# Kernel tuning notes

Measured on AMD Instinct MI355X. Metric: run time of the kernel, lower is better.

## Reference

```python
import math
import jax, jax.numpy as jnp
from jax import lax

D_MODEL = 1024
BATCH = 16
SEQ = 2048
DEPTH = 2
DEC_BATCH = 8
DEC_SEQ = 2048

HY_WIDTH = D_MODEL // 2
HY_ORDER = 2
FILT_EMB = 33
FILT_BANDS = (FILT_EMB - 1) // 2
FILT_HIDDEN = 64
DECAY_TARGET = 1e-2
FAST_DECAY_PCT = 0.3
SLOW_DECAY_PCT = 1.5
N_DIR = 2
HEAD_DIM = 64
N_Q_HEADS = (D_MODEL // 2) // HEAD_DIM
N_KV_HEADS = 2
GQA_GROUP = N_Q_HEADS // N_KV_HEADS
WINDOW = 128
BLOCK = 128
ROPE_THETA = 10000.0
ATTN_WIDTH = N_Q_HEADS * HEAD_DIM
KV_WIDTH = N_KV_HEADS * HEAD_DIM
HY_COLS = (HY_ORDER + 1) * HY_WIDTH
IN_COLS = HY_COLS + ATTN_WIDTH + 2 * KV_WIDTH + 2 * D_MODEL
SPLITS = (HY_COLS, HY_COLS + ATTN_WIDTH, HY_COLS + ATTN_WIDTH + KV_WIDTH,
          HY_COLS + ATTN_WIDTH + 2 * KV_WIDTH, HY_COLS + ATTN_WIDTH + 2 * KV_WIDTH + D_MODEL)
PEER_HEADS = 8
N_KEYS = 128
N_EXPERTS = N_KEYS * N_KEYS
PEER_TOPK = 16
PEER_QDIM = 256
PEER_HALF = PEER_QDIM // 2
PEER_CHUNK = 128
EPS = 1e-6


def rmsnorm(x, gain):
    x32 = x.astype(jnp.float32)
    y = x32 * lax.rsqrt(jnp.mean(x32 * x32, axis=-1, keepdims=True) + EPS)
    return y.astype(x.dtype) * gain


def rope(x):
    L = x.shape[1]
    inv = ROPE_THETA ** (-jnp.arange(0, HEAD_DIM, 2, dtype=jnp.float32) / HEAD_DIM)
    ang = jnp.arange(L, dtype=jnp.float32)[:, None] * inv[None, :]
    cos = jnp.cos(ang)[None, :, None, :]
    sin = jnp.sin(ang)[None, :, None, :]
    x32 = x.astype(jnp.float32)
    x1, x2 = x32[..., :HEAD_DIM // 2], x32[..., HEAD_DIM // 2:]
    return jnp.concatenate([x1 * cos - x2 * sin, x2 * cos + x1 * sin], axis=-1).astype(x.dtype)


def implicit_filters(L, w1, b1, freq, w2, b2, w3):
    f32 = jnp.float32
    t = jnp.linspace(0.0, 1.0, L, dtype=f32)[:, None]
    w = 2.0 * math.pi * jnp.arange(L, dtype=f32)[:, None] / L
    bands = jnp.linspace(1e-4, FILT_BANDS - 1, FILT_BANDS, dtype=f32)[None, :]
    z = jnp.concatenate([t, jnp.cos(bands * w), -jnp.sin(bands * w)], axis=-1)
    fr = freq.astype(f32)
    a = jnp.sin(fr * (z @ w1.astype(f32) + b1.astype(f32)))
    a = jnp.sin(fr * (a @ w2.astype(f32) + b2.astype(f32)))
    hf = (a @ w3.astype(f32)).reshape(L, HY_ORDER, N_DIR, HY_WIDTH)
    max_decay = math.log(DECAY_TARGET) / FAST_DECAY_PCT
    min_decay = math.log(DECAY_TARGET) / SLOW_DECAY_PCT
    deltas = jnp.linspace(min_decay, max_decay, HY_WIDTH, dtype=f32)
    hf = hf * jnp.exp(-t * jnp.abs(deltas))[:, None, None, :]
    h_full = jnp.concatenate([hf[:, :, 0], jnp.zeros((1, HY_ORDER, HY_WIDTH), f32), hf[:0:-1, :, 1]], axis=0)
    return jnp.fft.rfft(h_full, axis=0)


def fftconv(u, Hf, bias):
    L = u.shape[1]
    u32 = u.astype(jnp.float32)
    U = jnp.fft.rfft(u32, n=2 * L, axis=1)
    y = jnp.fft.irfft(U * Hf[None], n=2 * L, axis=1)[:, :L]
    return (y + u32 * bias.astype(jnp.float32)).astype(u.dtype)


def window_attention(q, k, v, sink):
    B, L = q.shape[0], q.shape[1]
    nb = L // BLOCK
    qb = q.reshape(B, nb, BLOCK, N_KV_HEADS, GQA_GROUP, HEAD_DIM)
    pad = ((0, 0), (BLOCK, BLOCK), (0, 0), (0, 0))
    kp = jnp.pad(k, pad).reshape(B, nb + 2, BLOCK, N_KV_HEADS, HEAD_DIM)
    vp = jnp.pad(v, pad).reshape(B, nb + 2, BLOCK, N_KV_HEADS, HEAD_DIM)
    kb = jnp.concatenate([kp[:, :-2], kp[:, 1:-1], kp[:, 2:]], axis=2)
    vb = jnp.concatenate([vp[:, :-2], vp[:, 1:-1], vp[:, 2:]], axis=2)
    s = jnp.einsum('bnqkgd,bnjkd->bnkgqj', qb, kb).astype(jnp.float32) * (HEAD_DIM ** -0.5)
    blk = jnp.arange(nb)[:, None, None] * BLOCK
    qpos = blk + jnp.arange(BLOCK)[None, :, None]
    kpos = blk - BLOCK + jnp.arange(3 * BLOCK)[None, None, :]
    valid = (jnp.abs(kpos - qpos) <= WINDOW) & (kpos >= 0) & (kpos < L)
    s = jnp.where(valid[None, :, None, None], s, -jnp.inf)
    sk = sink.astype(jnp.float32).reshape(N_KV_HEADS, GQA_GROUP)[None, None, :, :, None, None]
    m = jnp.maximum(jnp.max(s, axis=-1, keepdims=True), sk)
    p = jnp.exp(s - m)
    p = p / (jnp.sum(p, axis=-1, keepdims=True) + jnp.exp(sk - m))
    o = jnp.einsum('bnkgqj,bnjkd->bnqkgd', p.astype(v.dtype), vb)
    return o.reshape(B, L, ATTN_WIDTH)


def token_mixer(h, w_in, conv_w, conv_b, f_w1, f_b1, f_freq, f_w2, f_b2, f_w3, f_bias,
                q_gain, k_gain, sink, w_pa, w_pb, w_out):
    B, L, _ = h.shape
    z = h @ w_in
    hy, q, k, v, ga, gb = jnp.split(z, SPLITS, axis=-1)
    hp = jnp.pad(hy, ((0, 0), (1, 1), (0, 0)))
    hy = hp[:, :-2] * conv_w[0] + hp[:, 1:-1] * conv_w[1] + hp[:, 2:] * conv_w[2] + conv_b
    v0, x1, x2 = jnp.split(hy, HY_ORDER + 1, axis=-1)
    Hf = implicit_filters(L, f_w1, f_b1, f_freq, f_w2, f_b2, f_w3)
    zz = x1 * fftconv(v0, Hf[:, 0], f_bias[0])
    ya = x2 * fftconv(zz, Hf[:, 1], f_bias[1])
    q = rope(rmsnorm(q.reshape(B, L, N_Q_HEADS, HEAD_DIM), q_gain))
    k = rope(rmsnorm(k.reshape(B, L, N_KV_HEADS, HEAD_DIM), k_gain))
    v = v.reshape(B, L, N_KV_HEADS, HEAD_DIM)
    yb = window_attention(q, k, v, sink)
    merged = jax.nn.sigmoid(ga) * (ya @ w_pa) + jax.nn.sigmoid(gb) * (yb @ w_pb)
    return merged @ w_out


def peer(h, wq, k1, k2, u_tab, v_tab):
    B, L, D = h.shape
    T = B * L
    ht = h.reshape(T, D)
    q = (ht @ wq).reshape(T, PEER_HEADS, PEER_QDIM)
    s1 = jnp.einsum('thd,nd->thn', q[..., :PEER_HALF], k1).astype(jnp.float32)
    s2 = jnp.einsum('thd,nd->thn', q[..., PEER_HALF:], k2).astype(jnp.float32)
    v1, i1 = lax.top_k(s1, PEER_TOPK)
    v2, i2 = lax.top_k(s2, PEER_TOPK)
    cand = (v1[..., :, None] + v2[..., None, :]).reshape(T, PEER_HEADS, PEER_TOPK * PEER_TOPK)
    vs, ic = lax.top_k(cand, PEER_TOPK)
    e1 = jnp.take_along_axis(i1, ic // PEER_TOPK, axis=-1)
    e2 = jnp.take_along_axis(i2, ic % PEER_TOPK, axis=-1)
    idx = e1 * N_KEYS + e2
    g = jax.nn.softmax(vs, axis=-1).astype(h.dtype)
    nc = T // PEER_CHUNK

    def chunk(args):
        xc, ec, gc = args
        a = jnp.einsum('td,thkd->thk', xc, u_tab[ec])
        w = gc * jax.nn.gelu(a, approximate=False)
        return jnp.einsum('thk,thkd->td', w, v_tab[ec])

    y = lax.map(chunk, (ht.reshape(nc, PEER_CHUNK, D),
                        idx.reshape(nc, PEER_CHUNK, PEER_HEADS, PEER_TOPK),
                        g.reshape(nc, PEER_CHUNK, PEER_HEADS, PEER_TOPK)))
    return y.reshape(B, L, D)


def trunk(x, c, w_mod, b_mod, g_norm1, g_norm2, w_in, conv_w, conv_b, f_w1, f_b1, f_freq, f_w2, f_b2, f_w3,
          f_bias, q_gain, k_gain, sink, w_pa, w_pb, w_out, peer_wq, peer_k1, peer_k2, peer_u, peer_v):
    for l in range(DEPTH):
        mod = jax.nn.silu(c) @ w_mod[l] + b_mod[l]
        sh1, sc1, gt1, sh2, sc2, gt2 = [m[:, None, :] for m in jnp.split(mod, 6, axis=-1)]
        h = rmsnorm(x, g_norm1[l]) * (1.0 + sc1) + sh1
        x = x + gt1 * token_mixer(h, w_in[l], conv_w[l], conv_b[l], f_w1[l], f_b1[l], f_freq[l], f_w2[l],
                                  f_b2[l], f_w3[l], f_bias[l], q_gain[l], k_gain[l], sink[l],
                                  w_pa[l], w_pb[l], w_out[l])
        h = rmsnorm(x, g_norm2[l]) * (1.0 + sc2) + sh2
        x = x + gt2 * peer(h, peer_wq[l], peer_k1[l], peer_k2[l], peer_u[l], peer_v[l])
    return x


def setup_inputs(seed: int = 0) -> dict:
    key = jax.random.key(seed)
    ks = iter(jax.random.split(key, 32))
    f32 = jnp.float32

    def nrm(shape, scale):
        return jax.random.normal(next(ks), shape, f32) * scale

    def gain(shape):
        return 1.0 + nrm(shape, 0.02)

    D = D_MODEL
    return {
        'x_prompt': nrm((BATCH, SEQ, D), 1.0),
        'x_sample': nrm((DEC_BATCH, DEC_SEQ, D), 1.0),
        'c_prompt': nrm((BATCH, D), 1.0),
        'c_sample': nrm((DEC_BATCH, D), 1.0),
        'w_mod': nrm((DEPTH, D, 6 * D), 0.5 * D ** -0.5),
        'b_mod': nrm((DEPTH, 6 * D), 0.02),
        'g_norm1': gain((DEPTH, D)),
        'g_norm2': gain((DEPTH, D)),
        'w_in': nrm((DEPTH, D, IN_COLS), D ** -0.5),
        'conv_w': nrm((DEPTH, 3, HY_COLS), 3 ** -0.5),
        'conv_b': nrm((DEPTH, HY_COLS), 0.02),
        'f_w1': nrm((DEPTH, FILT_EMB, FILT_HIDDEN), FILT_EMB ** -0.5),
        'f_b1': nrm((DEPTH, FILT_HIDDEN), 0.02),
        'f_freq': gain((DEPTH, FILT_HIDDEN)),
        'f_w2': nrm((DEPTH, FILT_HIDDEN, FILT_HIDDEN), FILT_HIDDEN ** -0.5),
        'f_b2': nrm((DEPTH, FILT_HIDDEN), 0.02),
        'f_w3': nrm((DEPTH, FILT_HIDDEN, HY_ORDER * N_DIR * HY_WIDTH), 0.02),
        'f_bias': nrm((DEPTH, HY_ORDER, HY_WIDTH), 0.5),
        'q_gain': gain((DEPTH, HEAD_DIM)),
        'k_gain': gain((DEPTH, HEAD_DIM)),
        'sink': nrm((DEPTH, N_Q_HEADS), 0.5),
        'w_pa': nrm((DEPTH, HY_WIDTH, D), HY_WIDTH ** -0.5),
        'w_pb': nrm((DEPTH, ATTN_WIDTH, D), ATTN_WIDTH ** -0.5),
        'w_out': nrm((DEPTH, D, D), D ** -0.5),
        'peer_wq': nrm((DEPTH, D, PEER_HEADS * PEER_QDIM), D ** -0.5),
        'peer_k1': nrm((DEPTH, N_KEYS, PEER_HALF), PEER_HALF ** -0.5),
        'peer_k2': nrm((DEPTH, N_KEYS, PEER_HALF), PEER_HALF ** -0.5),
        'peer_u': nrm((DEPTH, N_EXPERTS, D), D ** -0.5),
        'peer_v': nrm((DEPTH, N_EXPERTS, D), PEER_HEADS ** -0.5),
    }


def reference(x_prompt, x_sample, c_prompt, c_sample, w_mod, b_mod, g_norm1, g_norm2, w_in, conv_w, conv_b,
              f_w1, f_b1, f_freq, f_w2, f_b2, f_w3, f_bias, q_gain, k_gain, sink, w_pa, w_pb, w_out,
              peer_wq, peer_k1, peer_k2, peer_u, peer_v):
    y_prompt = trunk(x_prompt, c_prompt, w_mod, b_mod, g_norm1, g_norm2, w_in, conv_w, conv_b, f_w1, f_b1,
                     f_freq, f_w2, f_b2, f_w3, f_bias, q_gain, k_gain, sink, w_pa, w_pb, w_out,
                     peer_wq, peer_k1, peer_k2, peer_u, peer_v)
    y_sample = trunk(x_sample, c_sample, w_mod, b_mod, g_norm1, g_norm2, w_in, conv_w, conv_b, f_w1, f_b1,
                     f_freq, f_w2, f_b2, f_w3, f_bias, q_gain, k_gain, sink, w_pa, w_pb, w_out,
                     peer_wq, peer_k1, peer_k2, peer_u, peer_v)
    return (y_prompt, y_sample)
```

## Files before the change

kernel.hip:

```cpp
#include <hip/hip_runtime.h>
#include <hip/hip_bf16.h>
#include <hip/hip_cooperative_groups.h>
#include <cstdio>
#include <cstdint>
namespace cg = cooperative_groups;

typedef unsigned short bf16_t;
using bf16x8 = __attribute__((ext_vector_type(8))) short;
using f32x16 = __attribute__((ext_vector_type(16))) float;

constexpr int DM = 1024;
constexpr int NB = 24;
constexpr int SEQ = 2048;
constexpr int NTOK = NB * SEQ;
constexpr int NBP = 16;
constexpr int INC = 4352;
constexpr int HYC = 1536;
constexpr int HYW = 512;
constexpr int QKVC = 768;
constexpr int TM = 192;
constexpr int NTILE = NTOK / TM;
constexpr int NTHR = 512;
constexpr int NEXP = 16384;
constexpr int SMEM_BYTES = 155648;
constexpr int I_TOK = 384;
constexpr int I_NJ = NTOK / I_TOK;
constexpr int I_TW = I_TOK / 8;
#ifndef REP_DE
#define REP_DE 1
#endif
#ifndef REP_C
#define REP_C 1
#endif
#ifndef REP_G
#define REP_G 1
#endif
#ifndef REP_I1
#define REP_I1 1
#endif
#ifndef REP_P0
#define REP_P0 1
#endif

struct Params {
  const float *x_prompt, *x_sample, *c_prompt, *c_sample, *w_mod, *b_mod, *g1, *g2, *w_in, *conv_w, *conv_b;
  const float *f_w1, *f_b1, *f_freq, *f_w2, *f_b2, *f_w3, *f_bias, *q_gain, *k_gain, *sink, *w_pa, *w_pb, *w_out;
  const float *peer_wq, *peer_k1, *peer_k2, *peer_u, *peer_v;
  float* out;
  bf16_t *WinT, *WpaT, *WpbT, *WoutT, *WcT, *Gf, *zT, *zqkv, *yaT, *yb, *hbuf, *merged, *yatok;
  unsigned char *tabU8, *tabV8;
  unsigned short* pidx;
  bf16_t* wbuf;
  float *pg, *pgu, *mod, *rope, *sclU, *sclV, *apart;
  unsigned* wq;
};

__device__ __forceinline__ float bf2f(bf16_t v) { return __uint_as_float(((unsigned)v) << 16); }
__device__ __forceinline__ bf16_t f2bf(float f) {
  unsigned u = __float_as_uint(f);
  u += 0x7FFFu + ((u >> 16) & 1u);
  return (bf16_t)(u >> 16);
}
__device__ __forceinline__ unsigned pack2(float a, float b) { return (unsigned)f2bf(a) | ((unsigned)f2bf(b) << 16); }
__device__ __forceinline__ float lo2f(unsigned u) { return __uint_as_float(u << 16); }
__device__ __forceinline__ float hi2f(unsigned u) { return __uint_as_float(u & 0xFFFF0000u); }

__device__ __forceinline__ int otid() { int t = threadIdx.x; asm volatile("" : "+v"(t)); return t; }
__device__ __forceinline__ int osgpr(int x) { asm volatile("" : "+s"(x)); return x; }
__device__ __forceinline__ void lds_barrier() { asm volatile("s_waitcnt lgkmcnt(0)\n\ts_barrier" ::: "memory"); }
__device__ __forceinline__ float wave_sum(float v) {
#pragma unroll
  for (int m = 32; m >= 1; m >>= 1) v += __shfl_xor(v, m, 64);
  return v;
}

__device__ __forceinline__ const float* xrow_in(const Params& p, int tok) {
  return (tok < NBP * SEQ) ? (p.x_prompt + (size_t)tok * DM) : (p.x_sample + (size_t)(tok - NBP * SEQ) * DM);
}
__device__ __forceinline__ const float* crow(const Params& p, int b) {
  return (b < NBP) ? (p.c_prompt + (size_t)b * DM) : (p.c_sample + (size_t)(b - NBP) * DM);
}

__device__ __forceinline__ void glds16(const bf16_t* g, char* l) {
  __builtin_amdgcn_global_load_lds((const __attribute__((address_space(1))) void*)g, (__attribute__((address_space(3))) void*)l, 16, 0, 0);
}
template <int NT>
__device__ __forceinline__ void gemm_core2(const bf16_t* __restrict__ A, int lda, const bf16_t* __restrict__ B, int ldb,
                                           int K, char* lds, f32x16 (&acc)[3][NT]) {
  constexpr int BROWS = 128 * NT;
  constexpr int STAGE = (192 + BROWS) * 128;
  const int tid = otid();
  const int lane = tid & 63, w = tid >> 6;
  const int wm = w >> 2, wn = w & 3;
#pragma unroll
  for (int i = 0; i < 3; ++i)
#pragma unroll
    for (int n = 0; n < NT; ++n)
#pragma unroll
      for (int j = 0; j < 16; ++j) acc[i][n][j] = 0.f;
  const int lr = lane >> 3, lc = lane & 7;
  const bf16_t* pa[3];
  const bf16_t* pb[2 * NT];
#pragma unroll
  for (int i = 0; i < 3; ++i) {
    const int row = (w + 8 * i) * 8 + lr;
    pa[i] = A + (size_t)row * lda + ((lc ^ ((row >> 1) & 7)) * 8);
  }
#pragma unroll
  for (int i = 0; i < 2 * NT; ++i) {
    const int row = (w + 8 * i) * 8 + lr;
    pb[i] = B + (size_t)row * ldb + ((lc ^ ((row >> 1) & 7)) * 8);
  }
  const int nk = K >> 6;
  lds_barrier();
  {
#pragma unroll
    for (int i = 0; i < 3; ++i) glds16(pa[i], lds + (w + 8 * i) * 1024);
#pragma unroll
    for (int i = 0; i < 2 * NT; ++i) glds16(pb[i], lds + 192 * 128 + (w + 8 * i) * 1024);
  }
  asm volatile("s_waitcnt vmcnt(0)" ::: "memory");
  __syncthreads();
  const int fr = lane & 31, hh = lane >> 5;
  int aoff[3], akey[3], boff[NT], bkey[NT];
#pragma unroll
  for (int mi = 0; mi < 3; ++mi) { const int r = wm * 96 + mi * 32 + fr; aoff[mi] = r * 128; akey[mi] = (r >> 1) & 7; }
#pragma unroll
  for (int ni = 0; ni < NT; ++ni) { const int r = wn * 32 * NT + ni * 32 + fr; boff[ni] = 192 * 128 + r * 128; bkey[ni] = (r >> 1) & 7; }
#pragma unroll 1
  for (int kt = 0; kt < nk; ++kt) {
    if (kt + 1 < nk) {
      char* sb = lds + ((kt + 1) & 1) * STAGE;
      const int ko = (kt + 1) << 6;
#pragma unroll
      for (int i = 0; i < 3; ++i) glds16(pa[i] + ko, sb + (w + 8 * i) * 1024);
#pragma unroll
      for (int i = 0; i < 2 * NT; ++i) glds16(pb[i] + ko, sb + 192 * 128 + (w + 8 * i) * 1024);
    }
    const char* st = lds + (kt & 1) * STAGE;
    bf16x8 afr[2][3], bfr[2][NT];
#pragma unroll
    for (int ni = 0; ni < NT; ++ni) bfr[0][ni] = *(const bf16x8*)(st + boff[ni] + ((hh ^ bkey[ni]) << 4));
#pragma unroll
    for (int mi = 0; mi < 3; ++mi) afr[0][mi] = *(const bf16x8*)(st + aoff[mi] + ((hh ^ akey[mi]) << 4));
#pragma unroll
    for (int kk = 0; kk < 4; ++kk) {
      const int cur = kk & 1, nxt = cur ^ 1;
      if (kk < 3) {
        const int kc = 2 * (kk + 1) + hh;
#pragma unroll
        for (int ni = 0; ni < NT; ++ni) bfr[nxt][ni] = *(const bf16x8*)(st + boff[ni] + ((kc ^ bkey[ni]) << 4));
#pragma unroll
        for (int mi = 0; mi < 3; ++mi) afr[nxt][mi] = *(const bf16x8*)(st + aoff[mi] + ((kc ^ akey[mi]) << 4));
      }
      __builtin_amdgcn_sched_barrier(0);
#pragma unroll
      for (int mi = 0; mi < 3; ++mi)
#pragma unroll
        for (int ni = 0; ni < NT; ++ni) acc[mi][ni] = __builtin_amdgcn_mfma_f32_32x32x16_bf16(afr[cur][mi], bfr[cur][ni], acc[mi][ni], 0, 0, 0);
      __builtin_amdgcn_sched_barrier(0);
    }
    asm volatile("s_waitcnt vmcnt(0)" ::: "memory");
    __syncthreads();
  }
}
template <int MODE>
__device__ __forceinline__ void gemm_f1(const bf16_t* __restrict__ A0, const bf16_t* __restrict__ A1, int lda,
                                        const bf16_t* __restrict__ B0, const bf16_t* __restrict__ B1, int ldb,
                                        char* lds, f32x16 (&acc)[3][2]) {
  constexpr int STAGE = (192 + 256) * 128;
  const int tid = otid();
  const int lane = tid & 63, w = tid >> 6;
  const int wm = w >> 2, wn = w & 3;
#pragma unroll
  for (int i = 0; i < 3; ++i)
#pragma unroll
    for (int n = 0; n < 2; ++n)
#pragma unroll
      for (int j = 0; j < 16; ++j) acc[i][n][j] = 0.f;
  const int lr = lane >> 3, lc = lane & 7;
  const bool hi = (w >= 4);
  int aofs[3];
  const bf16_t* pb[4];
#pragma unroll
  for (int i = 0; i < 3; ++i) {
    const int row = (w + 8 * i) * 8 + lr;
    aofs[i] = row * lda + ((lc ^ ((row >> 1) & 7)) * 8);
  }
#pragma unroll
  for (int i = 0; i < 4; ++i) {
    const int rb = (w + 8 * i) * 8 + lr;
    const int srow = i * 32 + (w & 3) * 8 + lr;
    pb[i] = (hi ? B1 : B0) + (size_t)srow * ldb + ((lc ^ ((rb >> 1) & 7)) * 8);
  }
  constexpr int NK = 16;
  auto issue = [&](int kt) {
    char* sb = lds + (kt & 1) * STAGE;
    const bf16_t* Ab = (MODE == 2 && kt >= 8) ? A1 : A0;
    const int ka = (MODE == 2) ? ((kt & 7) << 6) : (kt << 6);
#pragma unroll
    for (int i = 0; i < 3; ++i) glds16(Ab + aofs[i] + ka, sb + (w + 8 * i) * 1024);
    if (MODE == 1 || ((kt >= 8) == hi)) {
#pragma unroll
      for (int i = 0; i < 4; ++i) glds16(pb[i] + ka, sb + 192 * 128 + (w + 8 * i) * 1024);
    }
  };
// ... 737 lines not shown
#pragma unroll
    for (int i = 0; i < 4; ++i) {
      int pk = __builtin_amdgcn_cvt_pk_fp8_f32(v[rr][i].x * scale, v[rr][i].y * scale, 0, false);
      pk = __builtin_amdgcn_cvt_pk_fp8_f32(v[rr][i].z * scale, v[rr][i].w * scale, pk, true);
      const int x = 2 * i + (lane >> 5);
      *(int*)(dst + ((size_t)x * NEXP + e) * 128 + (lane & 31) * 4) = pk;
    }
    if (lane == 0) sc[e] = (mx > 0.f) ? mx * (1.f / 440.f) : 1.f;
  }
}

constexpr int DE_N_HY = 512, DE_N_AT = 768, DE_N_TB = 1024;
__device__ void phase_de(const Params& p, int l, char* smem) {
  const int total = DE_N_HY + DE_N_AT + DE_N_TB + (l == 0 ? P0B_TOTAL : 0);
  for (int it = next_item(p.wq + 100 + l, smem); it < total; it = next_item(p.wq + 100 + l, smem)) {
    if (it < DE_N_HY) hyena_item(p, l, it, smem);
    else if (it < DE_N_HY + DE_N_AT) attn_item(p, l, it - DE_N_HY, smem);
    else if (it < DE_N_HY + DE_N_AT + DE_N_TB) table_item(p, l, it - DE_N_HY - DE_N_AT);
    else p0b_item(p, it - DE_N_HY - DE_N_AT - DE_N_TB, smem);
  }
}

__device__ void phase_f(const Params& p, int tile, int l, bool from_inputs, char* smem) {
  const int tid = otid();
  const int tok0 = tile * TM;
#pragma unroll 4
  for (int e = tid; e < TM * 64; e += NTHR) {
    const int r = e % TM, cg8 = e / TM;
    const int tok = tok0 + r, b = tok >> 11, sq = tok & 2047;
    const bf16_t* src = p.yaT + ((size_t)b * HYW + cg8 * 8) * SEQ + sq;
    uint4 o;
    o.x = (unsigned)src[0] | ((unsigned)src[SEQ] << 16);
    o.y = (unsigned)src[2 * SEQ] | ((unsigned)src[3 * SEQ] << 16);
    o.z = (unsigned)src[4 * SEQ] | ((unsigned)src[5 * SEQ] << 16);
    o.w = (unsigned)src[6 * SEQ] | ((unsigned)src[7 * SEQ] << 16);
    *(uint4*)(p.yatok + (size_t)tok * HYW + cg8 * 8) = o;
  }
  __syncthreads();
  const bf16_t* Ah = p.hbuf + (size_t)tok0 * DM;
  const bf16_t* Aya = p.yatok + (size_t)tok0 * HYW;
  const bf16_t* Ayb = p.yb + (size_t)tok0 * HYW;
  const bf16_t* Win = p.WinT + (size_t)l * INC * DM;
  const bf16_t* Wpa = p.WpaT + (size_t)l * DM * HYW;
  const bf16_t* Wpb = p.WpbT + (size_t)l * DM * HYW;
  float* ct = (float*)smem;
  f32x16 acc[3][2];
  unsigned sgp[3][2][8];
#pragma unroll 1
  for (int nc = 0; nc < 8; ++nc) {
    gemm_f1<1>(Ah, Ah, DM, Win + (size_t)(2304 + nc * 128) * DM, Win + (size_t)(3328 + nc * 128) * DM, DM, smem, acc);
#pragma unroll
    for (int mi = 0; mi < 3; ++mi)
#pragma unroll
      for (int ni = 0; ni < 2; ++ni)
#pragma unroll
        for (int q = 0; q < 8; ++q)
          sgp[mi][ni][q] = pack2(__builtin_amdgcn_rcpf(1.f + __expf(-acc[mi][ni][2 * q])), __builtin_amdgcn_rcpf(1.f + __expf(-acc[mi][ni][2 * q + 1])));
    gemm_f1<2>(Aya, Ayb, HYW, Wpa + (size_t)(nc * 128) * HYW, Wpb + (size_t)(nc * 128) * HYW, HYW, smem, acc);
    {
      const int tid_ = otid(); const int lane = tid_ & 63, w = tid_ >> 6, wm = w >> 2, wn = w & 3;
      const int n = wn * 32 + (lane & 31);
#pragma unroll
      for (int mi = 0; mi < 3; ++mi)
#pragma unroll
        for (int q = 0; q < 8; ++q) {
          const float m0 = lo2f(sgp[mi][0][q]) * acc[mi][0][2 * q] + lo2f(sgp[mi][1][q]) * acc[mi][1][2 * q];
          const float m1 = hi2f(sgp[mi][0][q]) * acc[mi][0][2 * q + 1] + hi2f(sgp[mi][1][q]) * acc[mi][1][2 * q + 1];
          ct[ACC_ROW(wm, mi, 2 * q, lane) * 132 + n] = m0;
          ct[ACC_ROW(wm, mi, 2 * q + 1, lane) * 132 + n] = m1;
        }
    }
    lds_barrier();
    store_tile_bf16(ct, p.merged, DM, tok0, nc * 128);
  }
  __syncthreads();
  const bf16_t* Am = p.merged + (size_t)tok0 * DM;
  const bf16_t* Wo = p.WoutT + (size_t)l * DM * DM;
  f32x16 acc2[3][2];
#pragma unroll 1
  for (int nt = 0; nt < 4; ++nt) {
    gemm_core2<2>(Am, DM, Wo + (size_t)(nt * 256) * DM, DM, DM, smem, acc2);
#pragma unroll 1
    for (int half = 0; half < 2; ++half) {
      acc_to_lds<2>(acc2, ct, 132, half);
      lds_barrier();
#pragma unroll 4
      for (int it = tid; it < 192 * 32; it += NTHR) {
        const int c4 = it & 31, r = it >> 5;
        const int tok = tok0 + r, b = tok >> 11;
        const int n = nt * 256 + half * 128 + c4 * 4;
        const float4 a = *(const float4*)(ct + r * 132 + c4 * 4);
        const float4 gt = *(const float4*)(p.mod + ((size_t)l * NB + b) * 6144 + 2048 + n);
        const float* xs = from_inputs ? xrow_in(p, tok) : (p.out + (size_t)tok * DM);
        float4 xo = *(const float4*)(xs + n);
        xo.x += gt.x * a.x; xo.y += gt.y * a.y; xo.z += gt.z * a.z; xo.w += gt.w * a.w;
        *(float4*)(p.out + (size_t)tok * DM + n) = xo;
      }
      lds_barrier();
    }
  }
  __syncthreads();
}

__device__ __forceinline__ void sort16_desc(float (&v)[16]) {
#pragma unroll
  for (int k = 2; k <= 16; k <<= 1)
#pragma unroll
    for (int j = k >> 1; j >= 1; j >>= 1)
#pragma unroll
      for (int i = 0; i < 16; ++i) {
        const int l = i ^ j;
        if (l > i) {
          const float hi = fmaxf(v[i], v[l]), lo = fminf(v[i], v[l]);
          if ((i & k) == 0) { v[i] = hi; v[l] = lo; } else { v[i] = lo; v[l] = hi; }
        }
      }
}
__device__ __forceinline__ void merge16_desc(float (&top)[16], const float (&g)[16]) {
#pragma unroll
  for (int i = 0; i < 16; ++i) top[i] = fmaxf(top[i], g[15 - i]);
#pragma unroll
  for (int j = 8; j >= 1; j >>= 1)
#pragma unroll
    for (int i = 0; i < 16; ++i) {
      const int l = i ^ j;
      if (l > i) { const float hi = fmaxf(top[i], top[l]), lo = fminf(top[i], top[l]); top[i] = hi; top[l] = lo; }
    }
}
__device__ __forceinline__ void topk_insert(float (&key)[16], float kx) {
#pragma unroll
  for (int i = 0; i < 16; ++i) {
    const float hi = fmaxf(key[i], kx);
    kx = fminf(key[i], kx);
    key[i] = hi;
  }
}

__device__ void phase_g(const Params& p, int tile, int l, char* smem) {
  norm_rows(p, tile, l, 1, false, smem);
  const int tid = otid();
  const int tok0 = tile * TM;
  const bf16_t* Ah = p.hbuf + (size_t)tok0 * DM;
  const bf16_t* Wc = p.WcT + (size_t)l * 2048 * DM;
  float* sc = (float*)smem;
  f32x16 acc[3][2];
  float v1k[16], v2k[16];
#pragma unroll
  for (int i = 0; i < 16; ++i) { v1k[i] = 0.f; v2k[i] = 0.f; }
#pragma unroll 1
  for (int ch = 0; ch < 16; ++ch) {
    if ((ch & 1) == 0) gemm_core2<2>(Ah, DM, Wc + (size_t)(ch * 128) * DM, DM, DM, smem, acc);
    acc_to_lds<2>(acc, sc, 129, ch & 1);
    __syncthreads();
    if (tid < TM) {
      float key[16];
      const float* row = sc + tid * 129;
#pragma unroll
      for (int i = 0; i < 16; ++i) key[i] = __uint_as_float((__float_as_uint(row[i]) & 0xFFFFFF80u) | (unsigned)i);
      sort16_desc(key);
#pragma unroll 1
      for (int j0 = 16; j0 < 128; j0 += 16) {
        float g[16];
#pragma unroll
        for (int i = 0; i < 16; ++i) g[i] = __uint_as_float((__float_as_uint(row[j0 + i]) & 0xFFFFFF80u) | (unsigned)(j0 + i));
        sort16_desc(g);
        merge16_desc(key, g);
      }
      if ((ch & 1) == 0) {
#pragma unroll
        for (int i = 0; i < 16; ++i) v1k[i] = key[i];
      } else {
#pragma unroll
        for (int i = 0; i < 16; ++i) v2k[i] = key[i];
        float top[16];
#pragma unroll
        for (int i = 0; i < 16; ++i) top[i] = -INFINITY;
#pragma unroll
        for (int i = 0; i < 16; ++i)
#pragma unroll
          for (int j = 0; j < 16; ++j)
            if ((i + 1) * (j + 1) <= 16) {
              const float s = v1k[i] + v2k[j];
              const float ck = __uint_as_float((__float_as_uint(s) & 0xFFFFFF00u) | (unsigned)(i * 16 + j));
              topk_insert(top, ck);
            }
        const float mx = top[0];
        float ex[16], sum = 0.f;
#pragma unroll
        for (int k = 0; k < 16; ++k) { ex[k] = __expf(top[k] - mx); sum += ex[k]; }
        const float inv = 1.f / sum;
        const int hh = ch >> 1;
        const size_t ob = ((size_t)(tok0 + tid) * 8 + hh) * 16;
#pragma unroll
        for (int k = 0; k < 16; ++k) {
          const unsigned code = __float_as_uint(top[k]) & 0xFFu;
          const unsigned ii = code >> 4, jj = code & 15u;
          unsigned e1 = 0, e2 = 0;
#pragma unroll
          for (int q = 0; q < 16; ++q) {
            e1 = (ii == (unsigned)q) ? (__float_as_uint(v1k[q]) & 0x7Fu) : e1;
            e2 = (jj == (unsigned)q) ? (__float_as_uint(v2k[q]) & 0x7Fu) : e2;
          }
          const unsigned ee = e1 * 128 + e2;
          p.pidx[ob + k] = (unsigned short)ee;
          p.pg[ob + k] = ex[k] * inv * p.sclV[ee];
          p.pgu[ob + k] = p.sclU[ee];
        }
      }
    }
    __syncthreads();
  }
}

__device__ __forceinline__ unsigned xcc_id() { return (unsigned)__builtin_amdgcn_s_getreg((3 << 11) | 20) & 7u; }
__device__ __forceinline__ bool next_slice_item(unsigned* cnt, int& x, int& j, int& tries, char* smem, int tid) {
  int* sh = (int*)(smem + 8192);
  while (tries < 8) {
    __syncthreads();
    if (tid == 0) *sh = (int)atomicAdd(cnt + x, 1u);
    __syncthreads();
    j = *sh;
    if (j < I_NJ) return true;
    x = (x + 1) & 7; ++tries;
  }
  return false;
}
__device__ __forceinline__ float dpp_xor1(float v) { return __builtin_bit_cast(float, __builtin_amdgcn_update_dpp(0, __builtin_bit_cast(int, v), 0xB1, 0xF, 0xF, true)); }
__device__ __forceinline__ float dpp_xor2(float v) { return __builtin_bit_cast(float, __builtin_amdgcn_update_dpp(0, __builtin_bit_cast(int, v), 0x4E, 0xF, 0xF, true)); }
__device__ __forceinline__ float dpp_hmirror(float v) { return __builtin_bit_cast(float, __builtin_amdgcn_update_dpp(0, __builtin_bit_cast(int, v), 0x141, 0xF, 0xF, true)); }
__device__ __forceinline__ float dpp_ror8(float v) { return __builtin_bit_cast(float, __builtin_amdgcn_update_dpp(0, __builtin_bit_cast(int, v), 0x128, 0xF, 0xF, true)); }

struct I1Ctx { uint4 h0, h1, e0, e1; };
__device__ __forceinline__ void i1_load_ctx(const Params& p, int tok, int x, int g, int ch, I1Ctx& c) {
  const bf16_t* hr = p.hbuf + (size_t)tok * DM + x * 128 + ch * 16;
  c.h0 = *(const uint4*)hr; c.h1 = *(const uint4*)(hr + 8);
  const uint4* pi = (const uint4*)(p.pidx + (size_t)tok * 128 + g * 16);
  c.e0 = pi[0]; c.e1 = pi[1];
}
__device__ __forceinline__ void peer_issue_rows(const unsigned char* Tslice, unsigned lane_off, const uint4& e0, const uint4& e1, uint4 (&rows)[16]) {
  const unsigned ew[8] = {e0.x, e0.y, e0.z, e0.w, e1.x, e1.y, e1.z, e1.w};
#pragma unroll
  for (int rd = 0; rd < 16; ++rd) {
    const unsigned e = (ew[rd >> 1] >> (16 * (rd & 1))) & 0x3FFFu;
    rows[rd] = *(const uint4*)(Tslice + (e * 128u + lane_off));
  }
}
typedef _Float16 f16x2 __attribute__((ext_vector_type(2)));
__device__ __forceinline__ f16x2 bf2_to_h2(unsigned u) {
  f16x2 r; r[0] = (_Float16)lo2f(u); r[1] = (_Float16)hi2f(u); return r;
}
__device__ __forceinline__ void i1_compute(const I1Ctx& c, const uint4 (&rows)[16], float* dst, int ch) {
  f16x2 hs[8];
  hs[0] = bf2_to_h2(c.h0.x); hs[1] = bf2_to_h2(c.h0.y); hs[2] = bf2_to_h2(c.h0.z); hs[3] = bf2_to_h2(c.h0.w);
  hs[4] = bf2_to_h2(c.h1.x); hs[5] = bf2_to_h2(c.h1.y); hs[6] = bf2_to_h2(c.h1.z); hs[7] = bf2_to_h2(c.h1.w);
  float res[16];
#pragma unroll
  for (int rd = 0; rd < 16; ++rd) {
    const unsigned wd[4] = {rows[rd].x, rows[rd].y, rows[rd].z, rows[rd].w};
    float d0 = 0.f, d1 = 0.f;
#pragma unroll
    for (int q = 0; q < 4; ++q) {
      d0 = __builtin_amdgcn_fdot2(__builtin_amdgcn_cvt_scalef32_pk_f16_fp8((int)wd[q], 1.0f, false), hs[2 * q], d0, false);
      d1 = __builtin_amdgcn_fdot2(__builtin_amdgcn_cvt_scalef32_pk_f16_fp8((int)wd[q], 1.0f, true), hs[2 * q + 1], d1, false);
    }
    float d = d0 + d1;
    d += dpp_xor1(d); d += dpp_xor2(d); d += dpp_hmirror(d);
    res[rd] = d;
  }
  if (ch == 0) {
    float4* o = (float4*)dst;
    o[0] = make_float4(res[0], res[1], res[2], res[3]); o[1] = make_float4(res[4], res[5], res[6], res[7]);
    o[2] = make_float4(res[8], res[9], res[10], res[11]); o[3] = make_float4(res[12], res[13], res[14], res[15]);
  }
}

__device__ void phase_i1(const Params& p, int pass, char* smem) {
  const int tid = otid();
  const int lane = tid & 63, w = tid >> 6;
  const int g = lane >> 3, ch = lane & 7;
  int x = (int)xcc_id(), j = 0, tries = 0;
  while (next_slice_item(p.wq + pass * 8, x, j, tries, smem, tid)) {
    const unsigned char* Ux = p.tabU8 + (size_t)x * NEXP * 128;
    const unsigned loff = ch * 16;
    float* ap = p.apart + (size_t)x * NTOK * 128 + g * 16;
    const int tokb = j * I_TOK + w;
    I1Ctx c0, c1, c2;
    uint4 rowsA[16], rowsB[16];
    i1_load_ctx(p, tokb, x, g, ch, c0);
    i1_load_ctx(p, tokb + 8, x, g, ch, c1);
    i1_load_ctx(p, tokb + 16, x, g, ch, c2);
    peer_issue_rows(Ux, loff, c0.e0, c0.e1, rowsA);
#pragma unroll 1
    for (int i = 0; i < I_TW; i += 2) {
      I1Ctx c3, c4;
      peer_issue_rows(Ux, loff, c1.e0, c1.e1, rowsB);
      i1_load_ctx(p, tokb + 8 * min(i + 3, I_TW - 1), x, g, ch, c3);
      i1_compute(c0, rowsA, ap + (size_t)(tokb + 8 * i) * 128, ch);
      peer_issue_rows(Ux, loff, c2.e0, c2.e1, rowsA);
      i1_load_ctx(p, tokb + 8 * min(i + 4, I_TW - 1), x, g, ch, c4);
      i1_compute(c1, rowsB, ap + (size_t)(tokb + 8 * (i + 1)) * 128, ch);
      c0 = c2; c1 = c3; c2 = c4;
    }
  }
}

__device__ void phase_w(const Params& p) {
  const int tid = otid();
  const size_t npair8 = (size_t)NTOK * 128 / 8;
  for (size_t q8 = (size_t)blockIdx.x * NTHR + tid; q8 < npair8; q8 += (size_t)gridDim.x * NTHR) {
    const size_t q = q8 * 8;
    float a[8];
#pragma unroll
    for (int i = 0; i < 8; ++i) a[i] = 0.f;
#pragma unroll
    for (int xx = 0; xx < 8; ++xx) {
      const float4 v0 = *(const float4*)(p.apart + (size_t)xx * NTOK * 128 + q);
      const float4 v1 = *(const float4*)(p.apart + (size_t)xx * NTOK * 128 + q + 4);
      a[0] += v0.x; a[1] += v0.y; a[2] += v0.z; a[3] += v0.w; a[4] += v1.x; a[5] += v1.y; a[6] += v1.z; a[7] += v1.w;
    }
    const float4 u0 = *(const float4*)(p.pgu + q), u1 = *(const float4*)(p.pgu + q + 4);
    const float4 g0 = *(const float4*)(p.pg + q), g1 = *(const float4*)(p.pg + q + 4);
    const float su[8] = {u0.x, u0.y, u0.z, u0.w, u1.x, u1.y, u1.z, u1.w};
    const float sg[8] = {g0.x, g0.y, g0.z, g0.w, g1.x, g1.y, g1.z, g1.w};
    float wv[8];
#pragma unroll
    for (int i = 0; i < 8; ++i) {
      const float av = a[i] * su[i];
      wv[i] = sg[i] * 0.5f * av * (1.f + erff(av * 0.70710678118654752f));
    }
    uint4 o; o.x = pack2(wv[0], wv[1]); o.y = pack2(wv[2], wv[3]); o.z = pack2(wv[4], wv[5]); o.w = pack2(wv[6], wv[7]);
    *(uint4*)(p.wbuf + q) = o;
  }
}

struct I2Ctx { uint4 e0, e1; };
struct I2XG { uint4 w0, w1; float2 xv, gt; };
__device__ __forceinline__ void i2_load_ctx(const Params& p, int tok, int l, int x, int g, int ch, I2Ctx& c) {
  const unsigned off = (unsigned)tok * 256u + (unsigned)g * 32u;
  const uint4* pi = (const uint4*)((const char*)p.pidx + off);
  c.e0 = pi[0]; c.e1 = pi[1];
}
__device__ __forceinline__ void i2_load_xg(const Params& p, int tok, int l, int x, int g, int ch, I2XG& c) {
  const unsigned off = (unsigned)tok * 256u + (unsigned)g * 32u;
  const uint4* pw = (const uint4*)((const char*)p.wbuf + off);
  c.w0 = pw[0]; c.w1 = pw[1];
  const unsigned col = (unsigned)(x * 128 + ch * 16 + 2 * g);
  c.xv = *(const float2*)((const char*)p.out + ((unsigned)tok * 4096u + col * 4u));
  c.gt = *(const float2*)((const char*)p.mod + ((unsigned)(l * NB + (tok >> 11)) * 24576u + 20480u + col * 4u));
}
__device__ __forceinline__ void i2_compute(const Params& p, const I2XG& xg, const uint4 (&rows)[16], int tok, int x, int g, int ch) {
  const unsigned ww[8] = {xg.w0.x, xg.w0.y, xg.w0.z, xg.w0.w, xg.w1.x, xg.w1.y, xg.w1.z, xg.w1.w};
  f32x2 acc[8];
#pragma unroll
  for (int i = 0; i < 8; ++i) acc[i] = f32x2{0.f, 0.f};
#pragma unroll
  for (int rd = 0; rd < 16; ++rd) {
    const unsigned wd[4] = {rows[rd].x, rows[rd].y, rows[rd].z, rows[rd].w};
    const float wsc = (rd & 1) ? hi2f(ww[rd >> 1]) : lo2f(ww[rd >> 1]);
    const f32x2 sw = {wsc, wsc};
#pragma unroll
    for (int q = 0; q < 4; ++q) {
      acc[2 * q] += sw * __builtin_amdgcn_cvt_pk_f32_fp8((int)wd[q], false);
      acc[2 * q + 1] += sw * __builtin_amdgcn_cvt_pk_f32_fp8((int)wd[q], true);
    }
  }
  float r[16];
#pragma unroll
  for (int i = 0; i < 8; ++i) { r[2 * i] = acc[i][0]; r[2 * i + 1] = acc[i][1]; }
  const bool b2 = (g & 4) != 0, b1 = (g & 2) != 0, b0 = (g & 1) != 0;
  float r8[8];
#pragma unroll
  for (int i = 0; i < 8; ++i) {
    const float snd = b2 ? r[i] : r[i + 8];
    const float kp = b2 ? r[i + 8] : r[i];
    r8[i] = kp + __shfl_xor(snd, 32, 64);
  }
  float r4[4];
#pragma unroll
  for (int i = 0; i < 4; ++i) {
    const float snd = b1 ? r8[i] : r8[i + 4];
    const float kp = b1 ? r8[i + 4] : r8[i];
    r4[i] = kp + __shfl_xor(snd, 16, 64);
  }
  float r2[2];
#pragma unroll
  for (int i = 0; i < 2; ++i) {
    const float snd = b0 ? r4[i] : r4[i + 2];
    const float kp = b0 ? r4[i + 2] : r4[i];
    r2[i] = kp + dpp_ror8(snd);
  }
  float2 o;
  o.x = xg.xv.x + xg.gt.x * r2[0];
  o.y = xg.xv.y + xg.gt.y * r2[1];
  *(float2*)((char*)p.out + ((unsigned)tok * 4096u + (unsigned)(x * 128 + ch * 16 + 2 * g) * 4u)) = o;
}

__device__ void phase_i2(const Params& p, int l, int pass, char* smem) {
  const int tid = otid();
  const int lane = tid & 63, w = tid >> 6;
  const int g = lane >> 3, ch = lane & 7;
  int x = (int)xcc_id(), j = 0, tries = 0;
  while (next_slice_item(p.wq + pass * 8, x, j, tries, smem, tid)) {
    const unsigned char* Vx = p.tabV8 + (size_t)x * NEXP * 128;
    const unsigned loff = ch * 16;
    const int tokb = j * I_TOK + w;
    I2Ctx c0, c1;
    I2XG xa, xb;
    uint4 rowsA[16], rowsB[16];
    i2_load_ctx(p, tokb, l, x, g, ch, c0);
    i2_load_ctx(p, tokb + 8, l, x, g, ch, c1);
    peer_issue_rows(Vx, loff, c0.e0, c0.e1, rowsA);
    i2_load_xg(p, tokb, l, x, g, ch, xa);
    i2_load_ctx(p, tokb + 8 * min(2, I_TW - 1), l, x, g, ch, c0);
#pragma unroll 1
    for (int i = 0; i < I_TW; i += 2) {
      __builtin_amdgcn_sched_barrier(0);
      peer_issue_rows(Vx, loff, c1.e0, c1.e1, rowsB);
      i2_load_xg(p, tokb + 8 * (i + 1), l, x, g, ch, xb);
      i2_load_ctx(p, tokb + 8 * min(i + 3, I_TW - 1), l, x, g, ch, c1);
      __builtin_amdgcn_sched_barrier(0);
      i2_compute(p, xa, rowsA, tokb + 8 * i, x, g, ch);
      __builtin_amdgcn_sched_barrier(0);
      peer_issue_rows(Vx, loff, c0.e0, c0.e1, rowsA);
      i2_load_xg(p, tokb + 8 * min(i + 2, I_TW - 1), l, x, g, ch, xa);
      i2_load_ctx(p, tokb + 8 * min(i + 4, I_TW - 1), l, x, g, ch, c0);
      __builtin_amdgcn_sched_barrier(0);
      i2_compute(p, xb, rowsB, tokb + 8 * (i + 1), x, g, ch);
      __builtin_amdgcn_sched_barrier(0);
    }
  }
}

__device__ __forceinline__ void grid_bar(unsigned* cnt, unsigned& epoch) {
  ++epoch;
  const unsigned target = epoch * gridDim.x;
  __syncthreads();
  if (threadIdx.x == 0) {
    __builtin_amdgcn_fence(__ATOMIC_RELEASE, "agent");
    asm volatile("s_waitcnt vmcnt(0)" ::: "memory");
    __hip_atomic_fetch_add(cnt, 1u, __ATOMIC_RELAXED, __HIP_MEMORY_SCOPE_AGENT);
    while (__hip_atomic_load(cnt, __ATOMIC_RELAXED, __HIP_MEMORY_SCOPE_AGENT) < target) __builtin_amdgcn_s_sleep(1);
    __builtin_amdgcn_fence(__ATOMIC_ACQUIRE, "agent");
    asm volatile("s_waitcnt vmcnt(0)" ::: "memory");
  }
  __syncthreads();
}

__global__ void __launch_bounds__(NTHR) mega_kernel(Params p) {
  extern __shared__ __attribute__((aligned(16))) char smem[];
  cg::grid_group grid = cg::this_grid();
  unsigned epoch = 0;
  for (int rep = 0; rep < REP_P0; ++rep) phase_p0(p, smem);
  grid.sync();
  for (int l = 0; l < 2; ++l) {
    for (int rep = 0; rep < REP_C; ++rep)
    for (int tile = blockIdx.x; tile < NTILE; tile += gridDim.x) phase_c(p, tile, l, l == 0, smem);
    grid_bar(p.wq + 64, epoch);
    for (int rep = 0; rep < REP_DE; ++rep) phase_de(p, l, smem);
    grid_bar(p.wq + 64, epoch);
    for (int tile = blockIdx.x; tile < NTILE; tile += gridDim.x) {
      phase_f(p, tile, l, l == 0, smem);
      for (int rep = 0; rep < REP_G; ++rep) phase_g(p, tile, l, smem);
    }
    grid_bar(p.wq + 64, epoch);
    phase_i1(p, 2 * l, smem);
    grid_bar(p.wq + 64, epoch);
    phase_w(p);
    grid_bar(p.wq + 64, epoch);
    phase_i2(p, l, 2 * l + 1, smem);
    if (l == 0) grid_bar(p.wq + 64, epoch);
  }
}

extern "C" void kernel_launch(void* const* d_in, const int* in_sizes, int n_in, void* d_out, int out_size, void* d_ws,
                              size_t ws_size, hipStream_t stream) {
  Params p{};
  const float* const* in = (const float* const*)d_in;
  p.x_prompt = in[0]; p.x_sample = in[1]; p.c_prompt = in[2]; p.c_sample = in[3]; p.w_mod = in[4]; p.b_mod = in[5];
  p.g1 = in[6]; p.g2 = in[7]; p.w_in = in[8]; p.conv_w = in[9]; p.conv_b = in[10]; p.f_w1 = in[11]; p.f_b1 = in[12];
  p.f_freq = in[13]; p.f_w2 = in[14]; p.f_b2 = in[15]; p.f_w3 = in[16]; p.f_bias = in[17]; p.q_gain = in[18];
  p.k_gain = in[19]; p.sink = in[20]; p.w_pa = in[21]; p.w_pb = in[22]; p.w_out = in[23]; p.peer_wq = in[24];
  p.peer_k1 = in[25]; p.peer_k2 = in[26]; p.peer_u = in[27]; p.peer_v = in[28];
  p.out = (float*)d_out;
  char* ws = (char*)d_ws;
  size_t off = 0;
  auto carve = [&](size_t bytes) { char* r = ws + off; off += (bytes + 255) & ~(size_t)255; return r; };
  p.WinT = (bf16_t*)carve((size_t)2 * INC * DM * 2);
  p.WpaT = (bf16_t*)carve((size_t)2 * DM * HYW * 2);
  p.WpbT = (bf16_t*)carve((size_t)2 * DM * HYW * 2);
  p.WoutT = (bf16_t*)carve((size_t)2 * DM * DM * 2);
  p.WcT = (bf16_t*)carve((size_t)2 * 2048 * DM * 2);
  p.Gf = (bf16_t*)carve((size_t)2 * 2 * 512 * 4096 * 2);
  p.mod = (float*)carve((size_t)2 * NB * 6144 * 4);
  p.rope = (float*)carve((size_t)SEQ * 64 * 4);
  p.tabU8 = (unsigned char*)carve((size_t)NEXP * DM);
  p.tabV8 = (unsigned char*)carve((size_t)NEXP * DM);
  p.sclU = (float*)carve((size_t)NEXP * 4);
  p.sclV = (float*)carve((size_t)NEXP * 4);
  p.wq = (unsigned*)carve(1024);
  p.zT = (bf16_t*)carve((size_t)NB * HYC * SEQ * 2);
  p.yaT = (bf16_t*)carve((size_t)NTOK * HYW * 2);
  p.yb = (bf16_t*)carve((size_t)NTOK * HYW * 2);
  p.zqkv = (bf16_t*)carve((size_t)NTOK * QKVC * 2);
  p.hbuf = (bf16_t*)carve((size_t)NTOK * DM * 2);
  p.merged = p.zT;
  p.yatok = p.zT + (size_t)NTOK * DM;
  p.apart = (float*)p.zT;
  p.pidx = (unsigned short*)p.zqkv;
  p.pg = (float*)(p.zqkv + (size_t)NTOK * 128);
  p.pgu = p.pg + (size_t)NTOK * 128;
  p.wbuf = (bf16_t*)(p.pgu + (size_t)NTOK * 128);
  if (off > ws_size) fprintf(stderr, "workspace too small: need %zu have %zu\n", off, ws_size);

  static int grid_blocks = 0;
  if (!grid_blocks) {
    int dev = 0, cus = 0, per_cu = 0;
    hipGetDevice(&dev);
    hipDeviceGetAttribute(&cus, hipDeviceAttributeMultiprocessorCount, dev);
    hipFuncSetAttribute((const void*)mega_kernel, hipFuncAttributeMaxDynamicSharedMemorySize, SMEM_BYTES);
    hipOccupancyMaxActiveBlocksPerMultiprocessor(&per_cu, mega_kernel, NTHR, SMEM_BYTES);
    if (per_cu < 1) per_cu = 1;
    grid_blocks = cus * 1;
    if (grid_blocks > NTILE) grid_blocks = NTILE;
  }
  hipMemsetAsync(p.wq, 0, 1024, stream);
  void* args[] = {&p};
  hipError_t e = hipLaunchCooperativeKernel((const void*)mega_kernel, dim3(grid_blocks), dim3(NTHR), args, SMEM_BYTES, stream);
  if (e != hipSuccess) fprintf(stderr, "cooperative launch failed: %s (grid %d)\n", hipGetErrorString(e), grid_blocks);
}
```

Measured before the change: 6.493 ms.

## Split PEER top-k sort across thread pairs, store partials in bf16, defer scale lookups

The per-token top-16 selection over 128 sub-keys is split across two threads per token, with results exchanged through LDS. The product-key candidate search now sorts 50 pruned candidates in groups instead of doing serial insertions. Index decoding uses a small LDS byte table, and pidx/pg are written with vector stores. The per-slice PEER partial sums are stored in bf16 instead of fp32, halving that traffic, and the sclU/sclV gathers move into the combine phase so the pgu buffer is no longer needed. The cost is lower-precision partials and scattered scale gathers in phase_w.

```diff
diff --git a/kernel.hip b/kernel.hip
--- a/kernel.hip
+++ b/kernel.hip
@@ -51,7 +51,8 @@
   unsigned char *tabU8, *tabV8;
   unsigned short* pidx;
   bf16_t* wbuf;
-  float *pg, *pgu, *mod, *rope, *sclU, *sclV, *apart;
+  float *pg, *pgu, *mod, *rope, *sclU, *sclV;
+  bf16_t* apart;
   unsigned* wq;
 };
 
@@ -1095,38 +1096,62 @@
     if ((ch & 1) == 0) gemm_core2<2>(Ah, DM, Wc + (size_t)(ch * 128) * DM, DM, DM, smem, acc);
     acc_to_lds<2>(acc, sc, 129, ch & 1);
     __syncthreads();
-    if (tid < TM) {
-      float key[16];
-      const float* row = sc + tid * 129;
-#pragma unroll
-      for (int i = 0; i < 16; ++i) key[i] = __uint_as_float((__float_as_uint(row[i]) & 0xFFFFFF80u) | (unsigned)i);
+    float key[16];
+    const int ttok = tid % TM, part = tid / TM;
+    float* xch = (float*)(smem + 100352);
+    if (tid < 2 * TM) {
+      const float* row = sc + ttok * 129 + part * 64;
+#pragma unroll
+      for (int i = 0; i < 16; ++i) key[i] = __uint_as_float((__float_as_uint(row[i]) & 0xFFFFFF80u) | (unsigned)(part * 64 + i));
       sort16_desc(key);
 #pragma unroll 1
-      for (int j0 = 16; j0 < 128; j0 += 16) {
+      for (int j0 = 16; j0 < 64; j0 += 16) {
         float g[16];
 #pragma unroll
-        for (int i = 0; i < 16; ++i) g[i] = __uint_as_float((__float_as_uint(row[j0 + i]) & 0xFFFFFF80u) | (unsigned)(j0 + i));
+        for (int i = 0; i < 16; ++i) g[i] = __uint_as_float((__float_as_uint(row[j0 + i]) & 0xFFFFFF80u) | (unsigned)(part * 64 + j0 + i));
         sort16_desc(g);
         merge16_desc(key, g);
       }
+      if (part == 1) {
+#pragma unroll
+        for (int i = 0; i < 16; ++i) xch[ttok * 17 + i] = key[i];
+      }
+    }
+    __syncthreads();
+    if (tid < TM) {
+      {
+        float g[16];
+#pragma unroll
+        for (int i = 0; i < 16; ++i) g[i] = xch[tid * 17 + i];
+        merge16_desc(key, g);
+      }
       if ((ch & 1) == 0) {
 #pragma unroll
         for (int i = 0; i < 16; ++i) v1k[i] = key[i];
       } else {
 #pragma unroll
         for (int i = 0; i < 16; ++i) v2k[i] = key[i];
-        float top[16];
-#pragma unroll
-        for (int i = 0; i < 16; ++i) top[i] = -INFINITY;
-#pragma unroll
-        for (int i = 0; i < 16; ++i)
-#pragma unroll
-          for (int j = 0; j < 16; ++j)
-            if ((i + 1) * (j + 1) <= 16) {
-              const float s = v1k[i] + v2k[j];
-              const float ck = __uint_as_float((__float_as_uint(s) & 0xFFFFFF00u) | (unsigned)(i * 16 + j));
-              topk_insert(top, ck);
+        float top[16], grp[16];
+        {
+          constexpr int CI[64] = {0,0,0,0,0,0,0,0,0,0,0,0,0,0,0,0, 1,1,1,1,1,1,1,1, 2,2,2,2,2, 3,3,3,3, 4,4,4, 5,5, 6,6, 7,7, 8,9,10,11,12,13,14,15, 0,0,0,0,0,0,0,0,0,0,0,0,0,0};
+          constexpr int CJ[64] = {0,1,2,3,4,5,6,7,8,9,10,11,12,13,14,15, 0,1,2,3,4,5,6,7, 0,1,2,3,4, 0,1,2,3, 0,1,2, 0,1, 0,1, 0,1, 0,0,0,0,0,0,0,0, 0,0,0,0,0,0,0,0,0,0,0,0,0,0};
+#pragma unroll
+          for (int gq = 0; gq < 4; ++gq) {
+#pragma unroll
+            for (int i = 0; i < 16; ++i) {
+              const int c = gq * 16 + i;
+              if (c < 50) {
+                const float sv = v1k[CI[c]] + v2k[CJ[c]];
+                grp[i] = __uint_as_float((__float_as_uint(sv) & 0xFFFFFF00u) | (unsigned)(CI[c] * 16 + CJ[c]));
+              } else grp[i] = -INFINITY;
             }
+            sort16_desc(grp);
+            if (gq == 0) {
+#pragma unroll
+              for (int i = 0; i < 16; ++i) top[i] = grp[i];
+            } else merge16_desc(top, grp);
+          }
+        }
         const float mx = top[0];
         float ex[16], sum = 0.f;
 #pragma unroll
@@ -1134,21 +1159,31 @@
         const float inv = 1.f / sum;
         const int hh = ch >> 1;
         const size_t ob = ((size_t)(tok0 + tid) * 8 + hh) * 16;
+        unsigned char* ltab = (unsigned char*)(smem + 114688) + tid * 32;
+#pragma unroll
+        for (int q = 0; q < 4; ++q) {
+          unsigned w1 = 0, w2 = 0;
+#pragma unroll
+          for (int b4 = 0; b4 < 4; ++b4) {
+            w1 |= (__float_as_uint(v1k[4 * q + b4]) & 0x7Fu) << (8 * b4);
+            w2 |= (__float_as_uint(v2k[4 * q + b4]) & 0x7Fu) << (8 * b4);
+          }
+          *(unsigned*)(ltab + 4 * q) = w1;
+          *(unsigned*)(ltab + 16 + 4 * q) = w2;
+        }
+        unsigned ee[16];
 #pragma unroll
         for (int k = 0; k < 16; ++k) {
           const unsigned code = __float_as_uint(top[k]) & 0xFFu;
-          const unsigned ii = code >> 4, jj = code & 15u;
-          unsigned e1 = 0, e2 = 0;
-#pragma unroll
-          for (int q = 0; q < 16; ++q) {
-            e1 = (ii == (unsigned)q) ? (__float_as_uint(v1k[q]) & 0x7Fu) : e1;
-            e2 = (jj == (unsigned)q) ? (__float_as_uint(v2k[q]) & 0x7Fu) : e2;
-          }
-          const unsigned ee = e1 * 128 + e2;
-          p.pidx[ob + k] = (unsigned short)ee;
-          p.pg[ob + k] = ex[k] * inv * p.sclV[ee];
-          p.pgu[ob + k] = p.sclU[ee];
+          ee[k] = (unsigned)ltab[code >> 4] * 128u + (unsigned)ltab[16 + (code & 15u)];
         }
+        uint4 i0, i1;
+        i0.x = ee[0] | (ee[1] << 16); i0.y = ee[2] | (ee[3] << 16); i0.z = ee[4] | (ee[5] << 16); i0.w = ee[6] | (ee[7] << 16);
+        i1.x = ee[8] | (ee[9] << 16); i1.y = ee[10] | (ee[11] << 16); i1.z = ee[12] | (ee[13] << 16); i1.w = ee[14] | (ee[15] << 16);
+        *(uint4*)(p.pidx + ob) = i0; *(uint4*)(p.pidx + ob + 8) = i1;
+#pragma unroll
+        for (int q = 0; q < 4; ++q)
+          *(float4*)(p.pg + ob + 4 * q) = make_float4(ex[4 * q] * inv, ex[4 * q + 1] * inv, ex[4 * q + 2] * inv, ex[4 * q + 3] * inv);
       }
     }
     __syncthreads();
@@ -1192,7 +1227,7 @@
 __device__ __forceinline__ f16x2 bf2_to_h2(unsigned u) {
   f16x2 r; r[0] = (_Float16)lo2f(u); r[1] = (_Float16)hi2f(u); return r;
 }
-__device__ __forceinline__ void i1_compute(const I1Ctx& c, const uint4 (&rows)[16], float* dst, int ch) {
+__device__ __forceinline__ void i1_compute(const I1Ctx& c, const uint4 (&rows)[16], bf16_t* dst, int ch) {
   f16x2 hs[8];
   hs[0] = bf2_to_h2(c.h0.x); hs[1] = bf2_to_h2(c.h0.y); hs[2] = bf2_to_h2(c.h0.z); hs[3] = bf2_to_h2(c.h0.w);
   hs[4] = bf2_to_h2(c.h1.x); hs[5] = bf2_to_h2(c.h1.y); hs[6] = bf2_to_h2(c.h1.z); hs[7] = bf2_to_h2(c.h1.w);
@@ -1211,9 +1246,10 @@
     res[rd] = d;
   }
   if (ch == 0) {
-    float4* o = (float4*)dst;
-    o[0] = make_float4(res[0], res[1], res[2], res[3]); o[1] = make_float4(res[4], res[5], res[6], res[7]);
-    o[2] = make_float4(res[8], res[9], res[10], res[11]); o[3] = make_float4(res[12], res[13], res[14], res[15]);
+    uint4 o0, o1;
+    o0.x = pack2(res[0], res[1]); o0.y = pack2(res[2], res[3]); o0.z = pack2(res[4], res[5]); o0.w = pack2(res[6], res[7]);
+    o1.x = pack2(res[8], res[9]); o1.y = pack2(res[10], res[11]); o1.z = pack2(res[12], res[13]); o1.w = pack2(res[14], res[15]);
+    *(uint4*)dst = o0; *(uint4*)(dst + 8) = o1;
   }
 }
 
@@ -1225,7 +1261,7 @@
   while (next_slice_item(p.wq + pass * 8, x, j, tries, smem, tid)) {
     const unsigned char* Ux = p.tabU8 + (size_t)x * NEXP * 128;
     const unsigned loff = ch * 16;
-    float* ap = p.apart + (size_t)x * NTOK * 128 + g * 16;
+    bf16_t* ap = p.apart + (size_t)x * NTOK * 128 + g * 16;
     const int tokb = j * I_TOK + w;
     I1Ctx c0, c1, c2;
     uint4 rowsA[16], rowsB[16];
@@ -1257,14 +1293,21 @@
     for (int i = 0; i < 8; ++i) a[i] = 0.f;
 #pragma unroll
     for (int xx = 0; xx < 8; ++xx) {
-      const float4 v0 = *(const float4*)(p.apart + (size_t)xx * NTOK * 128 + q);
-      const float4 v1 = *(const float4*)(p.apart + (size_t)xx * NTOK * 128 + q + 4);
-      a[0] += v0.x; a[1] += v0.y; a[2] += v0.z; a[3] += v0.w; a[4] += v1.x; a[5] += v1.y; a[6] += v1.z; a[7] += v1.w;
-    }
-    const float4 u0 = *(const float4*)(p.pgu + q), u1 = *(const float4*)(p.pgu + q + 4);
+      const uint4 v = *(const uint4*)(p.apart + (size_t)xx * NTOK * 128 + q);
+      a[0] += lo2f(v.x); a[1] += hi2f(v.x); a[2] += lo2f(v.y); a[3] += hi2f(v.y);
+      a[4] += lo2f(v.z); a[5] += hi2f(v.z); a[6] += lo2f(v.w); a[7] += hi2f(v.w);
+    }
     const float4 g0 = *(const float4*)(p.pg + q), g1 = *(const float4*)(p.pg + q + 4);
-    const float su[8] = {u0.x, u0.y, u0.z, u0.w, u1.x, u1.y, u1.z, u1.w};
-    const float sg[8] = {g0.x, g0.y, g0.z, g0.w, g1.x, g1.y, g1.z, g1.w};
+    const uint4 ev = *(const uint4*)(p.pidx + q);
+    const unsigned ew[4] = {ev.x, ev.y, ev.z, ev.w};
+    float su[8], sg[8];
+    const float gg[8] = {g0.x, g0.y, g0.z, g0.w, g1.x, g1.y, g1.z, g1.w};
+#pragma unroll
+    for (int i = 0; i < 8; ++i) {
+      const unsigned e = (ew[i >> 1] >> (16 * (i & 1))) & 0x3FFFu;
+      su[i] = p.sclU[e];
+      sg[i] = gg[i] * p.sclV[e];
+    }
     float wv[8];
 #pragma unroll
     for (int i = 0; i < 8; ++i) {
@@ -1448,7 +1491,7 @@
   p.hbuf = (bf16_t*)carve((size_t)NTOK * DM * 2);
   p.merged = p.zT;
   p.yatok = p.zT + (size_t)NTOK * DM;
-  p.apart = (float*)p.zT;
+  p.apart = p.zT;
   p.pidx = (unsigned short*)p.zqkv;
   p.pg = (float*)(p.zqkv + (size_t)NTOK * 128);
   p.pgu = p.pg + (size_t)NTOK * 128;
```

Result: faster. 6.317 ms (-2.7%).
